# Performance work log

Hardware: AMD Instinct MI355X
Metric: run time of the kernel (lower is better)

## Reference

```python
import jax, jax.numpy as jnp
from jax import lax

D_MODEL = 1024
BATCH = 16
SEQ = 4096
DEPTH = 1
DEC_BATCH = 32
DEC_SEQ = 64
PAST_LEN = 2048

CHUNK = 64
D_HG = 512
HG_HEADS = 4
HG_DK = 128
HG_DV = 128
D_SW = 512
SW_HEADS = 8
SW_KV = 2
SW_GROUP = SW_HEADS // SW_KV
SW_HD = 64
WINDOW = 128
N_WIN = WINDOW // CHUNK
D_FF = 2816
D_IN = 4 * D_HG + (SW_HEADS + 2 * SW_KV) * SW_HD
N_MOD = 9
EPS = 1e-6


def rmsnorm(x, g):
    xf = x.astype(jnp.float32)
    y = xf * lax.rsqrt(jnp.mean(xf * xf, axis=-1, keepdims=True) + EPS)
    return (y * g.astype(jnp.float32)).astype(x.dtype)


def adaln(c, w, b):
    m = jax.nn.silu(c) @ w + b
    return jnp.split(m[:, None, :], N_MOD, axis=-1)


def modulate(x, g, shift, scale):
    return rmsnorm(x, g) * (1.0 + scale) + shift


def swiglu(h, w_up, w_down):
    gate, up = jnp.split(h @ w_up, 2, axis=-1)
    return (jax.nn.silu(gate) * up) @ w_down


def hgrn_lower_bound(lb_logits, layer):
    p = jax.nn.softmax(lb_logits.astype(jnp.float32), axis=0)
    return jnp.cumsum(p, axis=0)[layer]


def alibi_slopes():
    return jnp.exp2(-8.0 * jnp.arange(1, SW_HEADS + 1, dtype=jnp.float32) / SW_HEADS)


def in_projection(h, w_in, lb):
    lead = h.shape[:-1]
    o1 = 4 * D_HG
    o2 = o1 + SW_HEADS * SW_HD
    o3 = o2 + SW_KV * SW_HD
    q, f, i, og, sq, sk, sv = jnp.split(h @ w_in, [D_HG, 2 * D_HG, 3 * D_HG, o1, o2, o3], axis=-1)
    forget = lb + (1.0 - lb) * jax.nn.sigmoid(f.astype(jnp.float32))
    heads = lambda t, d: t.reshape(*lead, -1, d)
    hq = heads(jax.nn.silu(q.astype(jnp.float32)), HG_DK)
    hk = heads(1.0 - forget, HG_DK)
    hg = heads(jnp.log(forget), HG_DK)
    hv = heads(i.astype(jnp.float32), HG_DV)
    return hq, hk, hv, hg, heads(og, HG_DV), heads(sq, SW_HD), heads(sk, SW_HD), heads(sv, SW_HD)


def hgrn_chunk(S, q, k, v, g):
    L = q.shape[2]
    b = jnp.cumsum(g, axis=2)
    inter = jnp.einsum('bhtk,bhkv->bhtv', q * jnp.exp(b), S)
    causal = jnp.tril(jnp.ones((L, L), dtype=bool))
    diff = b[:, :, :, None, :] - b[:, :, None, :, :]
    decay = jnp.exp(jnp.where(causal[:, :, None], diff, -jnp.inf))
    A = jnp.einsum('bhtk,bhsk,bhtsk->bhts', q, k, decay)
    o = inter + jnp.einsum('bhts,bhsv->bhtv', A, v)
    b_last = b[:, :, -1:, :]
    S_new = jnp.exp(b_last[:, :, 0, :])[..., None] * S + jnp.einsum('bhsk,bhsv->bhkv', k * jnp.exp(b_last - b), v)
    return S_new, o


def hgrn_prompt(q, k, v, g):
    B, S_len = q.shape[:2]
    nc = S_len // CHUNK
    blocks = lambda t: t.reshape(B, nc, CHUNK, HG_HEADS, t.shape[-1]).transpose(1, 0, 3, 2, 4)
    S0 = jnp.zeros((B, HG_HEADS, HG_DK, HG_DV), jnp.float32)
    S_fin, o = lax.scan(lambda S, inp: hgrn_chunk(S, *inp), S0, (blocks(q), blocks(k), blocks(v), blocks(g)))
    o = o.transpose(1, 0, 3, 2, 4).reshape(B, S_len, HG_HEADS, HG_DV)
    return o, S_fin


def hgrn_readout(o, og, g_norm):
    y = rmsnorm(o, g_norm) * jax.nn.silu(og.astype(jnp.float32))
    return y.reshape(*o.shape[:-2], D_HG)


def sink_attention(q, k, v, q_pos, k_pos, k_valid, sinks):
    B, N, Lq = q.shape[:3]
    qg = q.reshape(B, N, Lq, SW_KV, SW_GROUP, SW_HD)
    s = jnp.einsum('bnqhgd,bnshd->bnhgqs', qg, k).astype(jnp.float32) * (SW_HD ** -0.5)
    slopes = alibi_slopes().reshape(SW_KV, SW_GROUP)
    dist = jnp.abs(q_pos[:, :, None] - k_pos[:, None, :]).astype(jnp.float32)
    s = s - slopes[None, None, :, :, None, None] * dist[None, :, None, None, :, :]
    s = jnp.where(k_valid[None, :, None, None, None, :], s, -jnp.inf)
    sink = sinks.astype(jnp.float32).reshape(SW_KV, SW_GROUP)[None, None, :, :, None, None]
    m = jnp.maximum(jnp.max(s, axis=-1, keepdims=True), sink)
    p = jnp.exp(s - m)
    p = p / (jnp.sum(p, axis=-1, keepdims=True) + jnp.exp(sink - m))
    o = jnp.einsum('bnhgqs,bnshd->bnqhgd', p.astype(v.dtype), v)
    return o.reshape(B, N, Lq, SW_HEADS * SW_HD)


def band_blocks(t):
    B, S_len = t.shape[:2]
    nc = S_len // CHUNK
    tp = jnp.pad(t, ((0, 0), (WINDOW, 0), (0, 0), (0, 0))).reshape(B, nc + N_WIN, CHUNK, SW_KV, SW_HD)
    return jnp.concatenate([tp[:, j:j + nc] for j in range(N_WIN + 1)], axis=2)


def mixer_prompt(h, w_in, lb, g_hgrn, sinks, w_out):
    B, S_len, _ = h.shape
    nc = S_len // CHUNK
    hq, hk, hv, hg, og, sq, sk, sv = in_projection(h, w_in, lb)
    o_hg, S_fin = hgrn_prompt(hq, hk, hv, hg)
    y_hg = hgrn_readout(o_hg, og, g_hgrn)
    q_pos = jnp.arange(nc)[:, None] * CHUNK + jnp.arange(CHUNK)[None, :]
    k_pos = jnp.arange(nc)[:, None] * CHUNK - WINDOW + jnp.arange((N_WIN + 1) * CHUNK)[None, :]
    y_sw = sink_attention(sq.reshape(B, nc, CHUNK, SW_HEADS, SW_HD), band_blocks(sk), band_blocks(sv),
                          q_pos, k_pos, k_pos >= 0, sinks).reshape(B, S_len, D_SW)
    out = jnp.concatenate([y_hg.astype(h.dtype), y_sw.astype(h.dtype)], axis=-1) @ w_out
    return out, S_fin, sk[:, -WINDOW:], sv[:, -WINDOW:]


def mixer_sample(h, S0, k_cache, v_cache, w_in, lb, g_hgrn, sinks, w_out):
    B, L, _ = h.shape
    hq, hk, hv, hg, og, sq, sk, sv = in_projection(h, w_in, lb)
    tr = lambda t: t.transpose(0, 2, 1, 3)
    S_new, o = hgrn_chunk(S0.astype(jnp.float32), tr(hq), tr(hk), tr(hv), tr(hg))
    y_hg = hgrn_readout(tr(o), og, g_hgrn)
    n_cache = k_cache.shape[1]
    k_all = jnp.concatenate([k_cache.astype(sk.dtype), sk], axis=1)
    v_all = jnp.concatenate([v_cache.astype(sv.dtype), sv], axis=1)
    q_pos = (n_cache + jnp.arange(L))[None, :]
    k_pos = jnp.arange(n_cache + L)[None, :]
    y_sw = sink_attention(sq.reshape(B, 1, L, SW_HEADS, SW_HD), k_all[:, None], v_all[:, None],
                          q_pos, k_pos, k_pos >= 0, sinks).reshape(B, L, D_SW)
    out = jnp.concatenate([y_hg.astype(h.dtype), y_sw.astype(h.dtype)], axis=-1) @ w_out
    return out, S_new, k_all[:, -WINDOW:], v_all[:, -WINDOW:]


def block(x, c, mix, w_ada, b_ada, g_ffn1, w_up1, w_down1, g_mix, g_ffn2, w_up2, w_down2):
    sh1, sc1, gt1, sh2, sc2, gt2, sh3, sc3, gt3 = adaln(c, w_ada, b_ada)
    x = x + 0.5 * gt1 * swiglu(modulate(x, g_ffn1, sh1, sc1), w_up1, w_down1)
    m, S_new, k_new, v_new = mix(modulate(x, g_mix, sh2, sc2))
    x = x + gt2 * m
    x = x + 0.5 * gt3 * swiglu(modulate(x, g_ffn2, sh3, sc3), w_up2, w_down2)
    return x, S_new, k_new, v_new


def setup_inputs(seed: int = 0) -> dict:
    key = jax.random.key(seed)
    ks = jax.random.split(key, 24)
    nrm = lambda k, shape, s=1.0: jax.random.normal(k, shape, jnp.float32) * s
    n_win = min(WINDOW, PAST_LEN)
    return {
        'x_prompt': nrm(ks[0], (BATCH, SEQ, D_MODEL)),
        'x_sample': nrm(ks[1], (DEC_BATCH, DEC_SEQ, D_MODEL)),
        'state_hgrn': nrm(ks[2], (DEPTH, DEC_BATCH, HG_HEADS, HG_DK, HG_DV), 0.5),
        'cache_k': nrm(ks[3], (DEPTH, DEC_BATCH, n_win, SW_KV, SW_HD)),
        'cache_v': nrm(ks[4], (DEPTH, DEC_BATCH, n_win, SW_KV, SW_HD)),
        'c_prompt': nrm(ks[5], (BATCH, D_MODEL)),
        'c_sample': nrm(ks[6], (DEC_BATCH, D_MODEL)),
        'w_ada': nrm(ks[7], (DEPTH, D_MODEL, N_MOD * D_MODEL), D_MODEL ** -0.5),
        'b_ada': nrm(ks[8], (DEPTH, N_MOD * D_MODEL), 0.01),
        'g_ffn1': 1.0 + nrm(ks[9], (DEPTH, D_MODEL), 0.02),
        'w_up1': nrm(ks[10], (DEPTH, D_MODEL, 2 * D_FF), D_MODEL ** -0.5),
        'w_down1': nrm(ks[11], (DEPTH, D_FF, D_MODEL), D_FF ** -0.5),
        'g_mix': 1.0 + nrm(ks[12], (DEPTH, D_MODEL), 0.02),
        'w_in': nrm(ks[13], (DEPTH, D_MODEL, D_IN), D_MODEL ** -0.5),
        'lb_logits': nrm(ks[14], (DEPTH + 1, D_HG), 0.1),
        'g_hgrn': 1.0 + nrm(ks[15], (DEPTH, HG_DV), 0.02),
        'sinks': nrm(ks[16], (DEPTH, SW_HEADS), 0.5),
        'w_out': nrm(ks[17], (DEPTH, D_MODEL, D_MODEL), D_MODEL ** -0.5),
        'g_ffn2': 1.0 + nrm(ks[18], (DEPTH, D_MODEL), 0.02),
        'w_up2': nrm(ks[19], (DEPTH, D_MODEL, 2 * D_FF), D_MODEL ** -0.5),
        'w_down2': nrm(ks[20], (DEPTH, D_FF, D_MODEL), D_FF ** -0.5),
        'g_final': 1.0 + nrm(ks[21], (D_MODEL,), 0.02),
    }


def reference(x_prompt, x_sample, state_hgrn, cache_k, cache_v, c_prompt, c_sample,
              w_ada, b_ada, g_ffn1, w_up1, w_down1, g_mix, w_in, lb_logits, g_hgrn, sinks,
              w_out, g_ffn2, w_up2, w_down2, g_final):
    xp, xs = x_prompt, x_sample
    sp_list, kp_list, vp_list, ss_list, ks_list, vs_list = [], [], [], [], [], []
    for l in range(DEPTH):
        lb = hgrn_lower_bound(lb_logits, l)
        ffn = (w_ada[l], b_ada[l], g_ffn1[l], w_up1[l], w_down1[l], g_mix[l], g_ffn2[l], w_up2[l], w_down2[l])
        mix_p = lambda h: mixer_prompt(h, w_in[l], lb, g_hgrn[l], sinks[l], w_out[l])
        mix_s = lambda h: mixer_sample(h, state_hgrn[l], cache_k[l], cache_v[l], w_in[l], lb, g_hgrn[l], sinks[l], w_out[l])
        xp, sp, kp, vp = block(xp, c_prompt, mix_p, *ffn)
        xs, ss, kss, vss = block(xs, c_sample, mix_s, *ffn)
        sp_list.append(sp); kp_list.append(kp); vp_list.append(vp)
        ss_list.append(ss); ks_list.append(kss); vs_list.append(vss)
    y_prompt = rmsnorm(xp, g_final)
    y_sample = rmsnorm(xs, g_final)
    new_state_hgrn_prompt = jnp.stack(sp_list)
    new_cache_k_prompt = jnp.stack(kp_list)
    new_cache_v_prompt = jnp.stack(vp_list)
    new_state_hgrn_sample = jnp.stack(ss_list)
    new_cache_k_sample = jnp.stack(ks_list)
    new_cache_v_sample = jnp.stack(vs_list)
    return (y_prompt, y_sample, new_state_hgrn_prompt, new_cache_k_prompt, new_cache_v_prompt, new_state_hgrn_sample, new_cache_k_sample, new_cache_v_sample)
```

## Files before the change

kernel.hip:

```cpp
#include <hip/hip_runtime.h>
#include <hip/hip_cooperative_groups.h>
#include <cstdio>
namespace cg = cooperative_groups;

#ifndef MK_LAUNCHES
#define MK_LAUNCHES 1
#endif

#define LAS __attribute__((address_space(3)))
typedef unsigned short bf16_t;
typedef short bf16x8 __attribute__((ext_vector_type(8)));
typedef float f32x4 __attribute__((ext_vector_type(4)));
typedef unsigned u32x4 __attribute__((ext_vector_type(4)));
typedef unsigned u32x2 __attribute__((ext_vector_type(2)));

constexpr int TP = 65536, TS = 2048, T = TP + TS, DM = 1024, DFF = 2816, DIN = 2816, NB = 48, NMOD = 9216;
constexpr int LDS_BYTES = 131072 + 8192;
constexpr int NPHASE = 12;

constexpr size_t O_Y = 0, O_STP = (size_t)T * DM, O_CKP = O_STP + 16 * 4 * 16384, O_CVP = O_CKP + 16 * 16384, O_STS = O_CVP + 16 * 16384,
                 O_CKS = O_STS + 32 * 4 * 16384, O_CVS = O_CKS + 32 * 16384;
constexpr size_t W_UP1 = 0, W_DN1 = W_UP1 + (size_t)2 * DFF * DM * 2, W_IN = W_DN1 + (size_t)DM * DFF * 2, W_OUT = W_IN + (size_t)DIN * DM * 2,
                 W_UP2 = W_OUT + (size_t)DM * DM * 2, W_DN2 = W_UP2 + (size_t)2 * DFF * DM * 2, W_MOD = W_DN2 + (size_t)DM * DFF * 2,
                 W_ZERO = W_MOD + (size_t)NB * NMOD * 4, W_H = W_ZERO + 65536, W_BIG = W_H + (size_t)T * DM * 2;
constexpr size_t Z_Q = 0, Z_K = Z_Q + (size_t)T * 512 * 2, Z_V = Z_K + (size_t)T * 512 * 2, Z_OG = Z_V + (size_t)T * 512 * 2, Z_SQ = Z_OG + (size_t)T * 512 * 2,
                 Z_G = Z_SQ + (size_t)T * 512 * 2, Z_SK = Z_G + (size_t)T * 512 * 4, Z_SV = Z_SK + (size_t)T * 128 * 2, Z_END = Z_SV + (size_t)T * 128 * 2;
constexpr size_t WS_NEED = W_BIG + Z_END;

struct Params {
    const float *x_p, *x_s, *state, *cache_k, *cache_v, *c_p, *c_s, *w_ada, *b_ada, *g_ffn1, *w_up1, *w_down1, *g_mix, *w_in, *lb_logits, *g_hgrn, *sinks, *w_out,
        *g_ffn2, *w_up2, *w_down2, *g_final;
    float* out;
    unsigned char* ws;
    int ph_lo, ph_hi;
};

typedef float f32x2 __attribute__((ext_vector_type(2)));
typedef __bf16 bf16x2_t __attribute__((ext_vector_type(2)));
__device__ __forceinline__ unsigned cvt_pk_bf16(float lo, float hi) { const f32x2 v = {lo, hi}; return __builtin_bit_cast(unsigned, __builtin_convertvector(v, bf16x2_t)); }
__device__ __forceinline__ float bf_lo(unsigned w) { return __uint_as_float(w << 16); }
__device__ __forceinline__ float bf_hi(unsigned w) { return __uint_as_float(w & 0xffff0000u); }
__device__ __forceinline__ float bf2f(bf16_t b) { return __uint_as_float(((unsigned)b) << 16); }
// ... 205 lines not shown
                bf16_t* z = (bf16_t*)(big + (bj ? Z_SV : Z_SK));
#pragma unroll
                for (int ai = 0; ai < 2; ++ai) {
                    float* cp = nullptr;
                    if (u.pm < 256) { if ((u.pm & 15) == 15 && ai == 1) cp = out + (bj ? O_CVP : O_CKP) + (size_t)(u.pm >> 4) * 16384 + (size_t)(wr * 64) * 128; }
                    else cp = out + (bj ? O_CVS : O_CKS) + (size_t)((u.pm - 256) * 4 + ai * 2 + wr) * 16384 + (size_t)64 * 128;
#pragma unroll
                    for (int m = 0; m < 4; ++m) {
                        const size_t row = (size_t)(row0 + ai * 128 + m * 16);
                        store8(z + row * 128 + cw, acc[ai][bj][m][0], acc[ai][bj][m][1]);
                        if (cp) { float* q = cp + (size_t)(m * 16 + fr) * 128 + cw; *(f32x4*)q = acc[ai][bj][m][0]; *(f32x4*)(q + 4) = acc[ai][bj][m][1]; }
                    }
                }
            }
        } else {
            const bool isq = pn < 2;
            const size_t zoff = pn < 2 ? Z_Q : (pn < 6 ? Z_V : (pn < 8 ? Z_OG : Z_SQ));
            const int cbase = (pn & 1) * 256;
            bf16_t* z = (bf16_t*)(big + zoff);
#pragma unroll
            for (int bj = 0; bj < 2; ++bj)
#pragma unroll
                for (int ai = 0; ai < 2; ++ai)
#pragma unroll
                    for (int m = 0; m < 4; ++m) {
                        const size_t row = (size_t)(row0 + ai * 128 + m * 16);
                        f32x4 a = acc[ai][bj][m][0], b = acc[ai][bj][m][1];
                        if (isq) {
#pragma unroll
                            for (int j = 0; j < 4; ++j) { a[j] = fsilu(a[j]); b[j] = fsilu(b[j]); }
                        }
// ... 78 lines not shown
    for (int t = blockIdx.x; t < 5184; t += gridDim.x) {
        if (t < 1408) cvt_tile(p.w_up1, (bf16_t*)(p.ws + W_UP1), DM, 2 * DFF, 1, t, tl);
        else if (t < 2112) cvt_tile(p.w_down1, (bf16_t*)(p.ws + W_DN1), DFF, DM, 0, t - 1408, tl);
        else if (t < 2816) cvt_tile(p.w_in, (bf16_t*)(p.ws + W_IN), DM, DIN, 0, t - 2112, tl);
        else if (t < 3072) cvt_tile(p.w_out, (bf16_t*)(p.ws + W_OUT), DM, DM, 0, t - 2816, tl);
        else if (t < 4480) cvt_tile(p.w_up2, (bf16_t*)(p.ws + W_UP2), DM, 2 * DFF, 1, t - 3072, tl);
        else cvt_tile(p.w_down2, (bf16_t*)(p.ws + W_DN2), DFF, DM, 0, t - 4480, tl);
    }
}

__device__ __forceinline__ float wave_sum(float v) {
#pragma unroll
    for (int o = 32; o > 0; o >>= 1) v += __shfl_xor(v, o);
    return v;
}
__device__ __forceinline__ void norm_mod_phase(const float* xa, const float* xb, const float* gvec, const float* mod, int shift_idx, int scale_idx, bf16_t* h) {
    const int wid = threadIdx.x >> 6, lane = threadIdx.x & 63;
    for (int row = blockIdx.x * 8 + wid; row < T; row += gridDim.x * 8) {
        const float* src = row < TP ? xa + (size_t)row * DM : xb + (size_t)(row - TP) * DM;
        const float* mrow = mod + (size_t)batch_of_row(row) * NMOD;
        f32x4 v[4];
#pragma unroll
        for (int i = 0; i < 2; ++i) { v[2 * i] = *(const f32x4*)(src + i * 512 + lane * 8); v[2 * i + 1] = *(const f32x4*)(src + i * 512 + lane * 8 + 4); }
        float ss = 0.f;
#pragma unroll
        for (int i = 0; i < 4; ++i) ss += v[i][0] * v[i][0] + v[i][1] * v[i][1] + v[i][2] * v[i][2] + v[i][3] * v[i][3];
        ss = wave_sum(ss);
        const float rstd = rsqrtf(ss * (1.0f / DM) + 1e-6f);
#pragma unroll
        for (int i = 0; i < 2; ++i) {
            const int c0 = i * 512 + lane * 8;
            float y[8];
#pragma unroll
            for (int q = 0; q < 2; ++q) {
                const f32x4 g = *(const f32x4*)(gvec + c0 + 4 * q), sc = *(const f32x4*)(mrow + scale_idx * DM + c0 + 4 * q), sh = *(const f32x4*)(mrow + shift_idx * DM + c0 + 4 * q);
#pragma unroll
                for (int j = 0; j < 4; ++j) y[4 * q + j] = v[2 * i + q][j] * rstd * g[j] * (1.0f + sc[j]) + sh[j];
            }
            u32x4 w; w.x = cvt_pk_bf16(y[0], y[1]); w.y = cvt_pk_bf16(y[2], y[3]); w.z = cvt_pk_bf16(y[4], y[5]); w.w = cvt_pk_bf16(y[6], y[7]);
            *(u32x4*)(h + (size_t)row * DM + c0) = w;
        }
    }
}
__device__ __forceinline__ void final_norm_phase(float* x, const float* gvec) {
    const int wid = threadIdx.x >> 6, lane = threadIdx.x & 63;
    for (int row = blockIdx.x * 8 + wid; row < T; row += gridDim.x * 8) {
        float* src = x + (size_t)row * DM;
        f32x4 v[4];
#pragma unroll
        for (int i = 0; i < 4; ++i) v[i] = *(const f32x4*)(src + i * 256 + lane * 4);
        float ss = 0.f;
#pragma unroll
        for (int i = 0; i < 4; ++i) ss += v[i][0] * v[i][0] + v[i][1] * v[i][1] + v[i][2] * v[i][2] + v[i][3] * v[i][3];
        ss = wave_sum(ss);
        const float rstd = rsqrtf(ss * (1.0f / DM) + 1e-6f);
#pragma unroll
        for (int i = 0; i < 4; ++i) { const f32x4 g = *(const f32x4*)(gvec + i * 256 + lane * 4); *(f32x4*)(src + i * 256 + lane * 4) = v[i] * rstd * g; }
    }
}

constexpr int HG_QS = 0, HG_KS = 17408, HG_KT = 34816, HG_VT = 53248, HG_AS = 71680, HG_ST = 80896, HG_DEC = 115712, HG_TOT = 116224, HG_SSQ = 118272;
__device__ __forceinline__ f32x4 mfma16(bf16x8 a, bf16x8 b, f32x4 c) { return __builtin_amdgcn_mfma_f32_16x16x32_bf16(a, b, c, 0, 0, 0); }

__device__ __forceinline__ void hgrn_unit(const Params& p, int row0, int nc, int h, const float* S0, float* Sout, LAS unsigned char* lds) {
    const unsigned char* big = p.ws + W_BIG;
    const bf16_t* zq = (const bf16_t*)(big + Z_Q); const bf16_t* zk = (const bf16_t*)(big + Z_K); const bf16_t* zv = (const bf16_t*)(big + Z_V);
    const bf16_t* zog = (const bf16_t*)(big + Z_OG); const float* zg = (const float*)(big + Z_G);
    bf16_t* ymix = (bf16_t*)(p.ws + W_H);
    LAS bf16_t* Qs = (LAS bf16_t*)(lds + HG_QS); LAS bf16_t* Ks = (LAS bf16_t*)(lds + HG_KS); LAS bf16_t* Kt = (LAS bf16_t*)(lds + HG_KT);
    LAS bf16_t* Vt = (LAS bf16_t*)(lds + HG_VT); LAS bf16_t* As = (LAS bf16_t*)(lds + HG_AS); LAS bf16_t* St = (LAS bf16_t*)(lds + HG_ST);
    LAS float* dec = (LAS float*)(lds + HG_DEC); LAS float* tot = (LAS float*)(lds + HG_TOT); LAS float* ssq = (LAS float*)(lds + HG_SSQ);
    const int tid = threadIdx.x, wid = __builtin_amdgcn_readfirstlane(tid >> 6), lane = tid & 63, fr = lane & 15, fq = lane >> 4;
    const int sg = wid >> 1, kc0 = (wid & 1) << 6, kcol = kc0 + lane;
    const int ttile = wid & 3, half = wid >> 2;
    const int vs = lane, v8 = wid;
    const unsigned lo_e = (unsigned)lane, lo_v = (unsigned)lane * 512u;

    __syncthreads();
    f32x4 Sacc[8];
#pragma unroll
    for (int vt = 0; vt < 8; ++vt) {
        {
// ... 2 lines not shown
            Sacc[vt] = (f32x4){sp[so], sp[so + 128], sp[so + 256], sp[so + 384]};
        }
        u32x2 w; w.x = cvt_pk_bf16(Sacc[vt][0], Sacc[vt][1]); w.y = cvt_pk_bf16(Sacc[vt][2], Sacc[vt][3]);
        *(LAS u32x2*)(St + (16 * vt + fr) * 136 + 16 * wid + 4 * fq) = w;
    }
    float gg[16]; bf16_t qq[16], kk[16]; u32x4 vv[2];
    {
        const size_t ub = ((size_t)row0 + 16 * sg) * 512 + h * 128 + kc0;
        const float* gp = zg + ub; const bf16_t* qp = zq + ub; const bf16_t* kp = zk + ub;
#pragma unroll
        for (int i = 0; i < 16; ++i) { gg[i] = gp[i * 512 + lo_e]; qq[i] = qp[i * 512 + lo_e]; kk[i] = kp[i * 512 + lo_e]; }
        const bf16_t* vp = zv + (size_t)row0 * 512 + h * 128 + v8 * 8;
#pragma unroll
        for (int i = 0; i < 2; ++i) vv[i] = *(const u32x4*)(vp + i * 64 + lo_v);
    }
    for (int c = 0; c < nc; ++c) {
        const size_t rowc = (size_t)row0 + (size_t)c * 64;
#pragma unroll
        for (int i = 1; i < 16; ++i) gg[i] += gg[i - 1];
        tot[sg * 128 + kcol] = gg[15];
        __syncthreads();
        {
            const float t0 = tot[kcol], t1 = tot[128 + kcol], t2 = tot[256 + kcol], t3 = tot[384 + kcol];
            const float off = (sg > 0 ? t0 : 0.f) + (sg > 1 ? t1 : 0.f) + (sg > 2 ? t2 : 0.f);
            const float blast = (t0 + t1) + (t2 + t3);
            const float edec = __expf(blast);
            if (sg == 0) dec[kcol] = edec;
            unsigned kt[8];
#pragma unroll
            for (int i = 0; i < 16; i += 2) {
                float kt2[2];
#pragma unroll
                for (int j = 0; j < 2; ++j) {
                    const float bb = off + gg[i + j];
                    const float eb = __expf(bb), einv = __expf(-bb);
                    const float qf = bf2f(qq[i + j]) * eb, kh = bf2f(kk[i + j]) * einv;
                    kt2[j] = kh * edec;
                    const int s = 16 * sg + i + j;
                    Qs[s * 136 + kcol] = (bf16_t)(cvt_pk_bf16(qf, 0.f) & 0xffffu);
                    Ks[s * 136 + kcol] = (bf16_t)(cvt_pk_bf16(kh, 0.f) & 0xffffu);
                }
                kt[i >> 1] = cvt_pk_bf16(kt2[0], kt2[1]);
            }
            *(LAS u32x4*)(Kt + kcol * 72 + 16 * sg) = (u32x4){kt[0], kt[1], kt[2], kt[3]};
            *(LAS u32x4*)(Kt + kcol * 72 + 16 * sg + 8) = (u32x4){kt[4], kt[5], kt[6], kt[7]};
#pragma unroll
            for (int i = 0; i < 2; ++i) {
                const int vb = (v8 + 8 * i) * 8;
#pragma unroll
                for (int j = 0; j < 4; ++j) { const unsigned w = vv[i][j]; Vt[(vb + 2 * j) * 72 + vs] = (bf16_t)(w & 0xffffu); Vt[(vb + 2 * j + 1) * 72 + vs] = (bf16_t)(w >> 16); }
            }
        }
        {
            const size_t rown = (size_t)row0 + (size_t)(c + 1 < nc ? c + 1 : c) * 64;
            const size_t ub = (rown + 16 * sg) * 512 + h * 128 + kc0;
            const float* gp = zg + ub; const bf16_t* qp = zq + ub; const bf16_t* kp = zk + ub;
#pragma unroll
            for (int i = 0; i < 16; ++i) { gg[i] = gp[i * 512 + lo_e]; qq[i] = qp[i * 512 + lo_e]; kk[i] = kp[i * 512 + lo_e]; }
// ... 52 lines not shown
            for (int k2 = 0; k2 < 2; ++k2) Ktf[k2] = *(const LAS bf16x8*)(Kt + (16 * wid + fr) * 72 + 32 * k2 + 8 * fq);
#pragma unroll
            for (int vt = 0; vt < 8; ++vt) {
                f32x4 s = Sacc[vt] * dk;
#pragma unroll
                for (int k2 = 0; k2 < 2; ++k2) { const bf16x8 Vf = *(const LAS bf16x8*)(Vt + (16 * vt + fr) * 72 + 32 * k2 + 8 * fq); s = mfma16(Ktf[k2], Vf, s); }
                Sacc[vt] = s;
            }
        }
        __syncthreads();
#pragma unroll
        for (int vt = 0; vt < 8; ++vt) {
            u32x2 w; w.x = cvt_pk_bf16(Sacc[vt][0], Sacc[vt][1]); w.y = cvt_pk_bf16(Sacc[vt][2], Sacc[vt][3]);
            *(LAS u32x2*)(St + (16 * vt + fr) * 136 + 16 * wid + 4 * fq) = w;
        }
        {
            const float tots = ssq[trow * 2] + ssq[trow * 2 + 1];
            const float r = rsqrtf(tots * (1.0f / 128.0f) + 1e-6f);
#pragma unroll
            for (int i = 0; i < 4; ++i) {
                const f32x4 gn = *(const f32x4*)(p.g_hgrn + 16 * (4 * half + i) + 4 * fq);
                const float o0 = Oacc[i][0] * r * gn[0] * fsilu(bf_lo(og[i].x)), o1 = Oacc[i][1] * r * gn[1] * fsilu(bf_hi(og[i].x));
                const float o2 = Oacc[i][2] * r * gn[2] * fsilu(bf_lo(og[i].y)), o3 = Oacc[i][3] * r * gn[3] * fsilu(bf_hi(og[i].y));
                u32x2 w; w.x = cvt_pk_bf16(o0, o1); w.y = cvt_pk_bf16(o2, o3);
                *(u32x2*)(ymix + (rowc + 16 * ttile) * DM + h * 128 + 64 * half + 16 * i + ((unsigned)fr * 1024u + 4u * fq)) = w;
            }
        }
    }
#pragma unroll
    for (int vt = 0; vt < 8; ++vt)
#pragma unroll
        for (int r = 0; r < 4; ++r) Sout[(size_t)(16 * wid + 4 * fq + r) * 128 + 16 * vt + fr] = Sacc[vt][r];
    __syncthreads();
}

constexpr int AT_KS = 0, AT_VT = 27648;
__device__ __forceinline__ void attn_unit(const Params& p, int a, LAS unsigned char* lds) {
    const unsigned char* big = p.ws + W_BIG;
    const bf16_t* zsq = (const bf16_t*)(big + Z_SQ); const bf16_t* zsk = (const bf16_t*)(big + Z_SK); const bf16_t* zsv = (const bf16_t*)(big + Z_SV);
    bf16_t* ymix = (bf16_t*)(p.ws + W_H);
    LAS bf16_t* Ks = (LAS bf16_t*)(lds + AT_KS); LAS bf16_t* Vt = (LAS bf16_t*)(lds + AT_VT);
    const int tid = threadIdx.x, wid = tid >> 6, lane = tid & 63, fr = lane & 15, fq = lane >> 4;
    int kvh, jb0; size_t row0; bool sample; int sb = 0, bb = 0, cc = 0;
    if (a < 2048) { bb = a >> 7; cc = (a >> 1) & 63; kvh = a & 1; row0 = (size_t)bb * 4096 + (size_t)cc * 64; jb0 = cc >= 2 ? 0 : 2 - cc; sample = false; }
    else { const int s2 = a - 2048; sb = s2 >> 1; kvh = s2 & 1; row0 = (size_t)TP + (size_t)sb * 64; jb0 = 0; sample = true; }
    __syncthreads();
    for (int jb = jb0; jb < 3; ++jb) {
// ... 64 lines not shown
                    union { u32x4 u; bf16x8 b; } vf;
                    const u32x2 lo = *(const LAS u32x2*)(Vt + (16 * dt + fr) * 200 + 32 * k6 + 4 * fq), hi = *(const LAS u32x2*)(Vt + (16 * dt + fr) * 200 + 32 * k6 + 16 + 4 * fq);
                    vf.u = (u32x4){lo.x, lo.y, hi.x, hi.y};
                    o[dt] = mfma16(vf.b, pf.b, o[dt]);
                }
            }
        }
#pragma unroll
        for (int dt = 0; dt < 4; ++dt) {
            u32x2 w; w.x = cvt_pk_bf16(o[dt][0] * rl, o[dt][1] * rl); w.y = cvt_pk_bf16(o[dt][2] * rl, o[dt][3] * rl);
            *(u32x2*)(ymix + (row0 + t) * DM + 512 + hh * 64 + 16 * dt + 4 * fq) = w;
        }
    }
}

__device__ __forceinline__ void mixer_phase(const Params& p, LAS unsigned char* lds) {
    if (blockIdx.x < 64) {
        const int u = blockIdx.x, b = u >> 2, h = u & 3;
#ifndef NO_HGRN
        hgrn_unit(p, b * 4096, 64, h, (const float*)(p.ws + W_ZERO), p.out + O_STP + (size_t)u * 16384, lds);
#endif
    } else {
        const int nb = gridDim.x - 64;
        for (int it = blockIdx.x - 64; it < 128 + 2112; it += nb) {
#ifndef NO_HGRN
            if (it < 128) { const int sb = it >> 2, h = it & 3; hgrn_unit(p, TP + sb * 64, 1, h, p.state + (size_t)it * 16384, p.out + O_STS + (size_t)it * 16384, lds); }
#else
            if (it < 128) {}
#endif
#ifndef NO_ATTN
            else attn_unit(p, it - 128, lds);
#endif
        }
    }
}

__global__ void __launch_bounds__(512, 2) mk_fwd(Params p) {
    extern __shared__ __attribute__((aligned(16))) unsigned char lds_raw[];
    LAS unsigned char* lds = (LAS unsigned char*)lds_raw;
    cg::grid_group grid = cg::this_grid();
    float* mod = (float*)(p.ws + W_MOD);
    bf16_t* hbuf = (bf16_t*)(p.ws + W_H);
    bf16_t* hidden = (bf16_t*)(p.ws + W_BIG);
    float* xres = p.out + O_Y;
    pg8::StaticOrder so;
#ifndef PH_MASK
#define PH_MASK 0xFFF
#endif
#define PHASE_BEGIN(i) if (((PH_MASK >> (i)) & 1) && p.ph_lo <= (i) && (i) < p.ph_hi) { if ((i) > p.ph_lo) grid.sync();
#define PHASE_END }
    PHASE_BEGIN(0) phase0(p, lds); PHASE_END
    PHASE_BEGIN(1) norm_mod_phase(p.x_p, p.x_s, p.g_ffn1, mod, 0, 1, hbuf); PHASE_END
    PHASE_BEGIN(2) { so.init(T, 2 * DFF, gridDim.x, blockIdx.x); pg8::Gemm g{hbuf, (const bf16_t*)(p.ws + W_UP1), T, 2 * DFF, DM}; EpiSwiglu e{hidden}; pg8::gemm_phase(lds, g, so, e); } PHASE_END
    PHASE_BEGIN(3) { so.init(T, DM, gridDim.x, blockIdx.x); pg8::Gemm g{hidden, (const bf16_t*)(p.ws + W_DN1), T, DM, DFF}; EpiResid e{p.x_p, p.x_s, xres, mod + 2 * DM, 0.5f}; pg8::gemm_phase(lds, g, so, e); } PHASE_END
    PHASE_BEGIN(4) norm_mod_phase(xres, xres + (size_t)TP * DM, p.g_mix, mod, 3, 4, hbuf); PHASE_END
    PHASE_BEGIN(5) { so.init(T, DIN, gridDim.x, blockIdx.x); pg8::Gemm g{hbuf, (const bf16_t*)(p.ws + W_IN), T, DIN, DM}; EpiInproj e{p.ws + W_BIG, p.lb_logits, p.out}; pg8::gemm_phase(lds, g, so, e); } PHASE_END
    PHASE_BEGIN(6) mixer_phase(p, lds); PHASE_END
    PHASE_BEGIN(7) { so.init(T, DM, gridDim.x, blockIdx.x); pg8::Gemm g{hbuf, (const bf16_t*)(p.ws + W_OUT), T, DM, DM}; EpiResid e{xres, xres + (size_t)TP * DM, xres, mod + 5 * DM, 1.0f}; pg8::gemm_phase(lds, g, so, e); } PHASE_END
    PHASE_BEGIN(8) norm_mod_phase(xres, xres + (size_t)TP * DM, p.g_ffn2, mod, 6, 7, hbuf); PHASE_END
    PHASE_BEGIN(9) { so.init(T, 2 * DFF, gridDim.x, blockIdx.x); pg8::Gemm g{hbuf, (const bf16_t*)(p.ws + W_UP2), T, 2 * DFF, DM}; EpiSwiglu e{hidden}; pg8::gemm_phase(lds, g, so, e); } PHASE_END
    PHASE_BEGIN(10) { so.init(T, DM, gridDim.x, blockIdx.x); pg8::Gemm g{hidden, (const bf16_t*)(p.ws + W_DN2), T, DM, DFF}; EpiResid e{xres, xres + (size_t)TP * DM, xres, mod + 8 * DM, 0.5f}; pg8::gemm_phase(lds, g, so, e); } PHASE_END
    PHASE_BEGIN(11) final_norm_phase(xres, p.g_final); PHASE_END
}

extern "C" void kernel_launch(void* const* d_in, const int* in_sizes, int n_in, void* d_out, int out_size, void* d_ws, size_t ws_size, hipStream_t stream) {
    static int grid_blocks = 0;
    if (!grid_blocks) {
        int dev = 0, cus = 0, per_cu = 0;
        hipGetDevice(&dev);
        hipDeviceGetAttribute(&cus, hipDeviceAttributeMultiprocessorCount, dev);
        hipFuncSetAttribute((const void*)mk_fwd, hipFuncAttributeMaxDynamicSharedMemorySize, LDS_BYTES);
        hipOccupancyMaxActiveBlocksPerMultiprocessor(&per_cu, (const void*)mk_fwd, 512, LDS_BYTES);
        if (per_cu < 1) per_cu = 1;
        grid_blocks = cus * per_cu;
        if (grid_blocks > 256) grid_blocks = 256;
        if (ws_size < WS_NEED) fprintf(stderr, "kernel_launch: workspace too small: %zu < %zu\n", ws_size, (size_t)WS_NEED);
    }
// ... 14 lines not shown
```

Measured before the change: 4.139 ms.

## Split prompt HGRN recurrence into four parallel segments with a state-fixup pass

The prompt HGRN recurrence used to run as 64 long sequential units, one per batch-head pair, each covering 64 chunks. It is now split into 256 units of 16 chunks each, which run from zero state and save the per-segment end state and cumulative decay. A new phase then carries the true incoming state into segments 1-3 through an extra MFMA correction on decay-scaled queries, and applies norm and gating. That phase also handles attention and sample HGRN work. The output-gate SiLU moves into the in-projection epilogue, and the norm phases now process two rows per wave iteration. In exchange the change adds a grid sync, more workspace, extra global reads and writes of Q and partial outputs, and uses bf16 for the rescaled queries, which may affect precision.

```diff
diff --git a/kernel.hip b/kernel.hip
--- a/kernel.hip
+++ b/kernel.hip
@@ -16,7 +16,7 @@
 
 constexpr int TP = 65536, TS = 2048, T = TP + TS, DM = 1024, DFF = 2816, DIN = 2816, NB = 48, NMOD = 9216;
 constexpr int LDS_BYTES = 131072 + 8192;
-constexpr int NPHASE = 12;
+constexpr int NPHASE = 13;
 
 constexpr size_t O_Y = 0, O_STP = (size_t)T * DM, O_CKP = O_STP + 16 * 4 * 16384, O_CVP = O_CKP + 16 * 16384, O_STS = O_CVP + 16 * 16384,
                  O_CKS = O_STS + 32 * 4 * 16384, O_CVS = O_CKS + 32 * 16384;
@@ -25,7 +25,7 @@
                  W_ZERO = W_MOD + (size_t)NB * NMOD * 4, W_H = W_ZERO + 65536, W_BIG = W_H + (size_t)T * DM * 2;
 constexpr size_t Z_Q = 0, Z_K = Z_Q + (size_t)T * 512 * 2, Z_V = Z_K + (size_t)T * 512 * 2, Z_OG = Z_V + (size_t)T * 512 * 2, Z_SQ = Z_OG + (size_t)T * 512 * 2,
                  Z_G = Z_SQ + (size_t)T * 512 * 2, Z_SK = Z_G + (size_t)T * 512 * 4, Z_SV = Z_SK + (size_t)T * 128 * 2, Z_END = Z_SV + (size_t)T * 128 * 2;
-constexpr size_t WS_NEED = W_BIG + Z_END;
+constexpr size_t W_SSEG = W_BIG + Z_END, W_DSEG = W_SSEG + (size_t)64 * 4 * 16384 * 4, WS_NEED = W_DSEG + (size_t)64 * 4 * 128 * 4;
 
 struct Params {
     const float *x_p, *x_s, *state, *cache_k, *cache_v, *c_p, *c_s, *w_ada, *b_ada, *g_ffn1, *w_up1, *w_down1, *g_mix, *w_in, *lb_logits, *g_hgrn, *sinks, *w_out,
@@ -261,7 +261,7 @@
                 }
             }
         } else {
-            const bool isq = pn < 2;
+            const bool isq = pn < 2 || pn == 6 || pn == 7;
             const size_t zoff = pn < 2 ? Z_Q : (pn < 6 ? Z_V : (pn < 8 ? Z_OG : Z_SQ));
             const int cbase = (pn & 1) * 256;
             bf16_t* z = (bf16_t*)(big + zoff);
@@ -370,58 +370,68 @@
     for (int o = 32; o > 0; o >>= 1) v += __shfl_xor(v, o);
     return v;
 }
+__device__ __forceinline__ void norm_mod_row(const f32x4 (&v)[4], const float* gvec, const float* mrow, int shift_idx, int scale_idx, bf16_t* hrow, int lane) {
+    float ss = 0.f;
+#pragma unroll
+    for (int i = 0; i < 4; ++i) ss += v[i][0] * v[i][0] + v[i][1] * v[i][1] + v[i][2] * v[i][2] + v[i][3] * v[i][3];
+    ss = wave_sum(ss);
+    const float rstd = rsqrtf(ss * (1.0f / DM) + 1e-6f);
+#pragma unroll
+    for (int i = 0; i < 2; ++i) {
+        const int c0 = i * 512 + lane * 8;
+        float y[8];
+#pragma unroll
+        for (int q = 0; q < 2; ++q) {
+            const f32x4 g = *(const f32x4*)(gvec + c0 + 4 * q), sc = *(const f32x4*)(mrow + scale_idx * DM + c0 + 4 * q), sh = *(const f32x4*)(mrow + shift_idx * DM + c0 + 4 * q);
+#pragma unroll
+            for (int j = 0; j < 4; ++j) y[4 * q + j] = v[2 * i + q][j] * rstd * g[j] * (1.0f + sc[j]) + sh[j];
+        }
+        u32x4 w; w.x = cvt_pk_bf16(y[0], y[1]); w.y = cvt_pk_bf16(y[2], y[3]); w.z = cvt_pk_bf16(y[4], y[5]); w.w = cvt_pk_bf16(y[6], y[7]);
+        *(u32x4*)(hrow + c0) = w;
+    }
+}
 __device__ __forceinline__ void norm_mod_phase(const float* xa, const float* xb, const float* gvec, const float* mod, int shift_idx, int scale_idx, bf16_t* h) {
-    const int wid = threadIdx.x >> 6, lane = threadIdx.x & 63;
-    for (int row = blockIdx.x * 8 + wid; row < T; row += gridDim.x * 8) {
-        const float* src = row < TP ? xa + (size_t)row * DM : xb + (size_t)(row - TP) * DM;
-        const float* mrow = mod + (size_t)batch_of_row(row) * NMOD;
-        f32x4 v[4];
-#pragma unroll
-        for (int i = 0; i < 2; ++i) { v[2 * i] = *(const f32x4*)(src + i * 512 + lane * 8); v[2 * i + 1] = *(const f32x4*)(src + i * 512 + lane * 8 + 4); }
-        float ss = 0.f;
-#pragma unroll
-        for (int i = 0; i < 4; ++i) ss += v[i][0] * v[i][0] + v[i][1] * v[i][1] + v[i][2] * v[i][2] + v[i][3] * v[i][3];
-        ss = wave_sum(ss);
-        const float rstd = rsqrtf(ss * (1.0f / DM) + 1e-6f);
-#pragma unroll
-        for (int i = 0; i < 2; ++i) {
-            const int c0 = i * 512 + lane * 8;
-            float y[8];
-#pragma unroll
-            for (int q = 0; q < 2; ++q) {
-                const f32x4 g = *(const f32x4*)(gvec + c0 + 4 * q), sc = *(const f32x4*)(mrow + scale_idx * DM + c0 + 4 * q), sh = *(const f32x4*)(mrow + shift_idx * DM + c0 + 4 * q);
-#pragma unroll
-                for (int j = 0; j < 4; ++j) y[4 * q + j] = v[2 * i + q][j] * rstd * g[j] * (1.0f + sc[j]) + sh[j];
-            }
-            u32x4 w; w.x = cvt_pk_bf16(y[0], y[1]); w.y = cvt_pk_bf16(y[2], y[3]); w.z = cvt_pk_bf16(y[4], y[5]); w.w = cvt_pk_bf16(y[6], y[7]);
-            *(u32x4*)(h + (size_t)row * DM + c0) = w;
-        }
+    const int wid = threadIdx.x >> 6, lane = threadIdx.x & 63, stride = gridDim.x * 8;
+    for (int row = blockIdx.x * 8 + wid; row < T; row += 2 * stride) {
+        const int row2 = row + stride; const bool has2 = row2 < T; const int r2 = has2 ? row2 : row;
+        const float* s1 = row < TP ? xa + (size_t)row * DM : xb + (size_t)(row - TP) * DM;
+        const float* s2 = r2 < TP ? xa + (size_t)r2 * DM : xb + (size_t)(r2 - TP) * DM;
+        f32x4 v1[4], v2[4];
+#pragma unroll
+        for (int i = 0; i < 2; ++i) { v1[2 * i] = *(const f32x4*)(s1 + i * 512 + lane * 8); v1[2 * i + 1] = *(const f32x4*)(s1 + i * 512 + lane * 8 + 4); }
+#pragma unroll
+        for (int i = 0; i < 2; ++i) { v2[2 * i] = *(const f32x4*)(s2 + i * 512 + lane * 8); v2[2 * i + 1] = *(const f32x4*)(s2 + i * 512 + lane * 8 + 4); }
+        norm_mod_row(v1, gvec, mod + (size_t)batch_of_row(row) * NMOD, shift_idx, scale_idx, h + (size_t)row * DM, lane);
+        if (has2) norm_mod_row(v2, gvec, mod + (size_t)batch_of_row(r2) * NMOD, shift_idx, scale_idx, h + (size_t)r2 * DM, lane);
     }
 }
 __device__ __forceinline__ void final_norm_phase(float* x, const float* gvec) {
-    const int wid = threadIdx.x >> 6, lane = threadIdx.x & 63;
-    for (int row = blockIdx.x * 8 + wid; row < T; row += gridDim.x * 8) {
-        float* src = x + (size_t)row * DM;
-        f32x4 v[4];
-#pragma unroll
-        for (int i = 0; i < 4; ++i) v[i] = *(const f32x4*)(src + i * 256 + lane * 4);
-        float ss = 0.f;
-#pragma unroll
-        for (int i = 0; i < 4; ++i) ss += v[i][0] * v[i][0] + v[i][1] * v[i][1] + v[i][2] * v[i][2] + v[i][3] * v[i][3];
-        ss = wave_sum(ss);
-        const float rstd = rsqrtf(ss * (1.0f / DM) + 1e-6f);
-#pragma unroll
-        for (int i = 0; i < 4; ++i) { const f32x4 g = *(const f32x4*)(gvec + i * 256 + lane * 4); *(f32x4*)(src + i * 256 + lane * 4) = v[i] * rstd * g; }
+    const int wid = threadIdx.x >> 6, lane = threadIdx.x & 63, stride = gridDim.x * 8;
+    for (int row = blockIdx.x * 8 + wid; row < T; row += 2 * stride) {
+        const int row2 = row + stride; const bool has2 = row2 < T; const int r2 = has2 ? row2 : row;
+        float* s1 = x + (size_t)row * DM; float* s2 = x + (size_t)r2 * DM;
+        f32x4 v1[4], v2[4];
+#pragma unroll
+        for (int i = 0; i < 4; ++i) v1[i] = *(const f32x4*)(s1 + i * 256 + lane * 4);
+#pragma unroll
+        for (int i = 0; i < 4; ++i) v2[i] = *(const f32x4*)(s2 + i * 256 + lane * 4);
+        float ss1 = 0.f, ss2 = 0.f;
+#pragma unroll
+        for (int i = 0; i < 4; ++i) { ss1 += v1[i][0] * v1[i][0] + v1[i][1] * v1[i][1] + v1[i][2] * v1[i][2] + v1[i][3] * v1[i][3]; ss2 += v2[i][0] * v2[i][0] + v2[i][1] * v2[i][1] + v2[i][2] * v2[i][2] + v2[i][3] * v2[i][3]; }
+        ss1 = wave_sum(ss1); ss2 = wave_sum(ss2);
+        const float r1 = rsqrtf(ss1 * (1.0f / DM) + 1e-6f), r2s = rsqrtf(ss2 * (1.0f / DM) + 1e-6f);
+#pragma unroll
+        for (int i = 0; i < 4; ++i) { const f32x4 g = *(const f32x4*)(gvec + i * 256 + lane * 4); *(f32x4*)(s1 + i * 256 + lane * 4) = v1[i] * r1 * g; if (has2) *(f32x4*)(s2 + i * 256 + lane * 4) = v2[i] * r2s * g; }
     }
 }
 
 constexpr int HG_QS = 0, HG_KS = 17408, HG_KT = 34816, HG_VT = 53248, HG_AS = 71680, HG_ST = 80896, HG_DEC = 115712, HG_TOT = 116224, HG_SSQ = 118272;
 __device__ __forceinline__ f32x4 mfma16(bf16x8 a, bf16x8 b, f32x4 c) { return __builtin_amdgcn_mfma_f32_16x16x32_bf16(a, b, c, 0, 0, 0); }
 
-__device__ __forceinline__ void hgrn_unit(const Params& p, int row0, int nc, int h, const float* S0, float* Sout, LAS unsigned char* lds) {
-    const unsigned char* big = p.ws + W_BIG;
-    const bf16_t* zq = (const bf16_t*)(big + Z_Q); const bf16_t* zk = (const bf16_t*)(big + Z_K); const bf16_t* zv = (const bf16_t*)(big + Z_V);
-    const bf16_t* zog = (const bf16_t*)(big + Z_OG); const float* zg = (const float*)(big + Z_G);
+__device__ __forceinline__ void hgrn_unit(const Params& p, int row0, int nc, int h, const float* S0, float* Sout, int mode, float* Dout, LAS unsigned char* lds) {
+    unsigned char* big = p.ws + W_BIG;
+    bf16_t* zq = (bf16_t*)(big + Z_Q); const bf16_t* zk = (const bf16_t*)(big + Z_K); const bf16_t* zv = (const bf16_t*)(big + Z_V);
+    const bf16_t* zog = (const bf16_t*)(big + Z_OG); float* zg = (float*)(big + Z_G);
     bf16_t* ymix = (bf16_t*)(p.ws + W_H);
     LAS bf16_t* Qs = (LAS bf16_t*)(lds + HG_QS); LAS bf16_t* Ks = (LAS bf16_t*)(lds + HG_KS); LAS bf16_t* Kt = (LAS bf16_t*)(lds + HG_KT);
     LAS bf16_t* Vt = (LAS bf16_t*)(lds + HG_VT); LAS bf16_t* As = (LAS bf16_t*)(lds + HG_AS); LAS bf16_t* St = (LAS bf16_t*)(lds + HG_ST);
@@ -454,6 +464,7 @@
 #pragma unroll
         for (int i = 0; i < 2; ++i) vv[i] = *(const u32x4*)(vp + i * 64 + lo_v);
     }
+    float ecum = 1.0f;
     for (int c = 0; c < nc; ++c) {
         const size_t rowc = (size_t)row0 + (size_t)c * 64;
 #pragma unroll
@@ -479,9 +490,11 @@
                     const int s = 16 * sg + i + j;
                     Qs[s * 136 + kcol] = (bf16_t)(cvt_pk_bf16(qf, 0.f) & 0xffffu);
                     Ks[s * 136 + kcol] = (bf16_t)(cvt_pk_bf16(kh, 0.f) & 0xffffu);
+                    if (mode) (zq + (rowc + 16 * sg) * 512 + h * 128 + kc0)[(i + j) * 512 + lo_e] = (bf16_t)(cvt_pk_bf16(qf * ecum, 0.f) & 0xffffu);
                 }
                 kt[i >> 1] = cvt_pk_bf16(kt2[0], kt2[1]);
             }
+            ecum *= edec;
             *(LAS u32x4*)(Kt + kcol * 72 + 16 * sg) = (u32x4){kt[0], kt[1], kt[2], kt[3]};
             *(LAS u32x4*)(Kt + kcol * 72 + 16 * sg + 8) = (u32x4){kt[4], kt[5], kt[6], kt[7]};
 #pragma unroll
@@ -564,23 +577,99 @@
             u32x2 w; w.x = cvt_pk_bf16(Sacc[vt][0], Sacc[vt][1]); w.y = cvt_pk_bf16(Sacc[vt][2], Sacc[vt][3]);
             *(LAS u32x2*)(St + (16 * vt + fr) * 136 + 16 * wid + 4 * fq) = w;
         }
-        {
+        if (mode == 0) {
             const float tots = ssq[trow * 2] + ssq[trow * 2 + 1];
             const float r = rsqrtf(tots * (1.0f / 128.0f) + 1e-6f);
 #pragma unroll
             for (int i = 0; i < 4; ++i) {
                 const f32x4 gn = *(const f32x4*)(p.g_hgrn + 16 * (4 * half + i) + 4 * fq);
-                const float o0 = Oacc[i][0] * r * gn[0] * fsilu(bf_lo(og[i].x)), o1 = Oacc[i][1] * r * gn[1] * fsilu(bf_hi(og[i].x));
-                const float o2 = Oacc[i][2] * r * gn[2] * fsilu(bf_lo(og[i].y)), o3 = Oacc[i][3] * r * gn[3] * fsilu(bf_hi(og[i].y));
+                const float o0 = Oacc[i][0] * r * gn[0] * bf_lo(og[i].x), o1 = Oacc[i][1] * r * gn[1] * bf_hi(og[i].x);
+                const float o2 = Oacc[i][2] * r * gn[2] * bf_lo(og[i].y), o3 = Oacc[i][3] * r * gn[3] * bf_hi(og[i].y);
                 u32x2 w; w.x = cvt_pk_bf16(o0, o1); w.y = cvt_pk_bf16(o2, o3);
                 *(u32x2*)(ymix + (rowc + 16 * ttile) * DM + h * 128 + 64 * half + 16 * i + ((unsigned)fr * 1024u + 4u * fq)) = w;
             }
+        } else {
+#pragma unroll
+            for (int i = 0; i < 4; ++i) *(f32x4*)(zg + (rowc + 16 * ttile) * 512 + h * 128 + 64 * half + 16 * i + ((unsigned)fr * 512u + 4u * fq)) = Oacc[i];
         }
     }
 #pragma unroll
     for (int vt = 0; vt < 8; ++vt)
 #pragma unroll
         for (int r = 0; r < 4; ++r) Sout[(size_t)(16 * wid + 4 * fq + r) * 128 + 16 * vt + fr] = Sacc[vt][r];
+    if (Dout && sg == 0) Dout[kcol] = ecum;
+    __syncthreads();
+}
+
+__device__ __forceinline__ void hgrn_fix_unit(const Params& p, int bh, int seg, LAS unsigned char* lds) {
+    const unsigned char* big = p.ws + W_BIG;
+    const bf16_t* zq = (const bf16_t*)(big + Z_Q); const bf16_t* zog = (const bf16_t*)(big + Z_OG); const float* zg = (const float*)(big + Z_G);
+    const float* sseg = (const float*)(p.ws + W_SSEG) + (size_t)bh * 4 * 16384; const float* dseg = (const float*)(p.ws + W_DSEG) + (size_t)bh * 4 * 128;
+    bf16_t* ymix = (bf16_t*)(p.ws + W_H);
+    LAS bf16_t* St = (LAS bf16_t*)(lds + HG_ST); LAS float* ssq = (LAS float*)(lds + HG_SSQ);
+    const int tid = threadIdx.x, wid = __builtin_amdgcn_readfirstlane(tid >> 6), lane = tid & 63, fr = lane & 15, fq = lane >> 4;
+    const int ttile = wid & 3, half = wid >> 2, trow = 16 * ttile + fr, h = bh & 3;
+    const size_t row0 = (size_t)(bh >> 2) * 4096 + (size_t)seg * 1024;
+    __syncthreads();
+    {
+        f32x4 S[8];
+        const unsigned so = (unsigned)fq * 512u + fr;
+#pragma unroll
+        for (int vt = 0; vt < 8; ++vt) { const float* sp = sseg + (size_t)(16 * wid) * 128 + 16 * vt; S[vt] = (f32x4){sp[so], sp[so + 128], sp[so + 256], sp[so + 384]}; }
+        for (int j = 1; j <= seg; ++j) {
+            if (j == seg && seg != 3) break;
+            const f32x4 d = *(const f32x4*)(dseg + j * 128 + 16 * wid + 4 * fq);
+            if (j == seg) {
+                float* so_ = p.out + O_STP + (size_t)bh * 16384;
+#pragma unroll
+                for (int vt = 0; vt < 8; ++vt) { const float* sp = sseg + (size_t)j * 16384 + (size_t)(16 * wid) * 128 + 16 * vt; float* op = so_ + (size_t)(16 * wid) * 128 + 16 * vt;
+                    op[so] = d[0] * S[vt][0] + sp[so]; op[so + 128] = d[1] * S[vt][1] + sp[so + 128]; op[so + 256] = d[2] * S[vt][2] + sp[so + 256]; op[so + 384] = d[3] * S[vt][3] + sp[so + 384]; }
+            } else {
+#pragma unroll
+                for (int vt = 0; vt < 8; ++vt) { const float* sp = sseg + (size_t)j * 16384 + (size_t)(16 * wid) * 128 + 16 * vt;
+                    S[vt] = (f32x4){d[0] * S[vt][0] + sp[so], d[1] * S[vt][1] + sp[so + 128], d[2] * S[vt][2] + sp[so + 256], d[3] * S[vt][3] + sp[so + 384]}; }
+            }
+        }
+#pragma unroll
+        for (int vt = 0; vt < 8; ++vt) { u32x2 w; w.x = cvt_pk_bf16(S[vt][0], S[vt][1]); w.y = cvt_pk_bf16(S[vt][2], S[vt][3]); *(LAS u32x2*)(St + (16 * vt + fr) * 136 + 16 * wid + 4 * fq) = w; }
+    }
+    __syncthreads();
+    bf16x8 Sf[4][4];
+#pragma unroll
+    for (int i = 0; i < 4; ++i)
+#pragma unroll
+        for (int k4 = 0; k4 < 4; ++k4) Sf[i][k4] = *(const LAS bf16x8*)(St + (16 * (4 * half + i) + fr) * 136 + 32 * k4 + 8 * fq);
+    f32x4 gn[4];
+#pragma unroll
+    for (int i = 0; i < 4; ++i) gn[i] = *(const f32x4*)(p.g_hgrn + 16 * (4 * half + i) + 4 * fq);
+    const unsigned lo_q = (unsigned)fr * 512u + 8u * fq, lo_o = (unsigned)fr * 512u + 4u * fq;
+    for (int c = 0; c < 16; ++c) {
+        const size_t rowt = row0 + (size_t)c * 64 + 16 * ttile;
+        bf16x8 Qf[4]; f32x4 acc[4]; u32x2 og[4];
+#pragma unroll
+        for (int k4 = 0; k4 < 4; ++k4) Qf[k4] = *(const bf16x8*)(zq + rowt * 512 + h * 128 + 32 * k4 + lo_q);
+#pragma unroll
+        for (int i = 0; i < 4; ++i) { acc[i] = *(const f32x4*)(zg + rowt * 512 + h * 128 + 64 * half + 16 * i + lo_o); og[i] = *(const u32x2*)(zog + rowt * 512 + h * 128 + 64 * half + 16 * i + lo_o); }
+        float sq = 0.f;
+#pragma unroll
+        for (int i = 0; i < 4; ++i) {
+#pragma unroll
+            for (int k4 = 0; k4 < 4; ++k4) acc[i] = mfma16(Sf[i][k4], Qf[k4], acc[i]);
+            sq += acc[i][0] * acc[i][0] + acc[i][1] * acc[i][1] + acc[i][2] * acc[i][2] + acc[i][3] * acc[i][3];
+        }
+        sq += __shfl_xor(sq, 16); sq += __shfl_xor(sq, 32);
+        LAS float* sp = ssq + (c & 1) * 128;
+        if (fq == 0) sp[trow * 2 + half] = sq;
+        __syncthreads();
+        const float r = rsqrtf((sp[trow * 2] + sp[trow * 2 + 1]) * (1.0f / 128.0f) + 1e-6f);
+#pragma unroll
+        for (int i = 0; i < 4; ++i) {
+            const float o0 = acc[i][0] * r * gn[i][0] * bf_lo(og[i].x), o1 = acc[i][1] * r * gn[i][1] * bf_hi(og[i].x);
+            const float o2 = acc[i][2] * r * gn[i][2] * bf_lo(og[i].y), o3 = acc[i][3] * r * gn[i][3] * bf_hi(og[i].y);
+            u32x2 w; w.x = cvt_pk_bf16(o0, o1); w.y = cvt_pk_bf16(o2, o3);
+            *(u32x2*)(ymix + rowt * DM + h * 128 + 64 * half + 16 * i + ((unsigned)fr * 1024u + 4u * fq)) = w;
+        }
+    }
     __syncthreads();
 }
 
@@ -675,24 +764,18 @@
     }
 }
 
-__device__ __forceinline__ void mixer_phase(const Params& p, LAS unsigned char* lds) {
-    if (blockIdx.x < 64) {
-        const int u = blockIdx.x, b = u >> 2, h = u & 3;
-#ifndef NO_HGRN
-        hgrn_unit(p, b * 4096, 64, h, (const float*)(p.ws + W_ZERO), p.out + O_STP + (size_t)u * 16384, lds);
-#endif
-    } else {
-        const int nb = gridDim.x - 64;
-        for (int it = blockIdx.x - 64; it < 128 + 2112; it += nb) {
-#ifndef NO_HGRN
-            if (it < 128) { const int sb = it >> 2, h = it & 3; hgrn_unit(p, TP + sb * 64, 1, h, p.state + (size_t)it * 16384, p.out + O_STS + (size_t)it * 16384, lds); }
-#else
-            if (it < 128) {}
-#endif
-#ifndef NO_ATTN
-            else attn_unit(p, it - 128, lds);
-#endif
-        }
+__device__ __forceinline__ void mixer_phase_a(const Params& p, LAS unsigned char* lds) {
+    for (int u = blockIdx.x; u < 256; u += gridDim.x) {
+        const int bh = u >> 2, seg = u & 3, b = bh >> 2, h = bh & 3;
+        hgrn_unit(p, b * 4096 + seg * 1024, 16, h, (const float*)(p.ws + W_ZERO), (float*)(p.ws + W_SSEG) + (size_t)u * 16384, seg ? 1 : 0,
+                  (float*)(p.ws + W_DSEG) + (size_t)u * 128, lds);
+    }
+}
+__device__ __forceinline__ void mixer_phase_b(const Params& p, LAS unsigned char* lds) {
+    for (int it = blockIdx.x; it < 192 + 2112 + 128; it += gridDim.x) {
+        if (it < 192) hgrn_fix_unit(p, it / 3, 1 + it % 3, lds);
+        else if (it < 192 + 2112) attn_unit(p, it - 192, lds);
+        else { const int su = it - 192 - 2112, sb = su >> 2, h = su & 3; hgrn_unit(p, TP + sb * 64, 1, h, p.state + (size_t)su * 16384, p.out + O_STS + (size_t)su * 16384, 0, nullptr, lds); }
     }
 }
 
@@ -706,7 +789,7 @@
     float* xres = p.out + O_Y;
     pg8::StaticOrder so;
 #ifndef PH_MASK
-#define PH_MASK 0xFFF
+#define PH_MASK 0x1FFF
 #endif
 #define PHASE_BEGIN(i) if (((PH_MASK >> (i)) & 1) && p.ph_lo <= (i) && (i) < p.ph_hi) { if ((i) > p.ph_lo) grid.sync();
 #define PHASE_END }
@@ -716,12 +799,13 @@
     PHASE_BEGIN(3) { so.init(T, DM, gridDim.x, blockIdx.x); pg8::Gemm g{hidden, (const bf16_t*)(p.ws + W_DN1), T, DM, DFF}; EpiResid e{p.x_p, p.x_s, xres, mod + 2 * DM, 0.5f}; pg8::gemm_phase(lds, g, so, e); } PHASE_END
     PHASE_BEGIN(4) norm_mod_phase(xres, xres + (size_t)TP * DM, p.g_mix, mod, 3, 4, hbuf); PHASE_END
     PHASE_BEGIN(5) { so.init(T, DIN, gridDim.x, blockIdx.x); pg8::Gemm g{hbuf, (const bf16_t*)(p.ws + W_IN), T, DIN, DM}; EpiInproj e{p.ws + W_BIG, p.lb_logits, p.out}; pg8::gemm_phase(lds, g, so, e); } PHASE_END
-    PHASE_BEGIN(6) mixer_phase(p, lds); PHASE_END
-    PHASE_BEGIN(7) { so.init(T, DM, gridDim.x, blockIdx.x); pg8::Gemm g{hbuf, (const bf16_t*)(p.ws + W_OUT), T, DM, DM}; EpiResid e{xres, xres + (size_t)TP * DM, xres, mod + 5 * DM, 1.0f}; pg8::gemm_phase(lds, g, so, e); } PHASE_END
-    PHASE_BEGIN(8) norm_mod_phase(xres, xres + (size_t)TP * DM, p.g_ffn2, mod, 6, 7, hbuf); PHASE_END
-    PHASE_BEGIN(9) { so.init(T, 2 * DFF, gridDim.x, blockIdx.x); pg8::Gemm g{hbuf, (const bf16_t*)(p.ws + W_UP2), T, 2 * DFF, DM}; EpiSwiglu e{hidden}; pg8::gemm_phase(lds, g, so, e); } PHASE_END
-    PHASE_BEGIN(10) { so.init(T, DM, gridDim.x, blockIdx.x); pg8::Gemm g{hidden, (const bf16_t*)(p.ws + W_DN2), T, DM, DFF}; EpiResid e{xres, xres + (size_t)TP * DM, xres, mod + 8 * DM, 0.5f}; pg8::gemm_phase(lds, g, so, e); } PHASE_END
-    PHASE_BEGIN(11) final_norm_phase(xres, p.g_final); PHASE_END
+    PHASE_BEGIN(6) mixer_phase_a(p, lds); PHASE_END
+    PHASE_BEGIN(7) mixer_phase_b(p, lds); PHASE_END
+    PHASE_BEGIN(8) { so.init(T, DM, gridDim.x, blockIdx.x); pg8::Gemm g{hbuf, (const bf16_t*)(p.ws + W_OUT), T, DM, DM}; EpiResid e{xres, xres + (size_t)TP * DM, xres, mod + 5 * DM, 1.0f}; pg8::gemm_phase(lds, g, so, e); } PHASE_END
+    PHASE_BEGIN(9) norm_mod_phase(xres, xres + (size_t)TP * DM, p.g_ffn2, mod, 6, 7, hbuf); PHASE_END
+    PHASE_BEGIN(10) { so.init(T, 2 * DFF, gridDim.x, blockIdx.x); pg8::Gemm g{hbuf, (const bf16_t*)(p.ws + W_UP2), T, 2 * DFF, DM}; EpiSwiglu e{hidden}; pg8::gemm_phase(lds, g, so, e); } PHASE_END
+    PHASE_BEGIN(11) { so.init(T, DM, gridDim.x, blockIdx.x); pg8::Gemm g{hidden, (const bf16_t*)(p.ws + W_DN2), T, DM, DFF}; EpiResid e{xres, xres + (size_t)TP * DM, xres, mod + 8 * DM, 0.5f}; pg8::gemm_phase(lds, g, so, e); } PHASE_END
+    PHASE_BEGIN(12) final_norm_phase(xres, p.g_final); PHASE_END
 }
 
 extern "C" void kernel_launch(void* const* d_in, const int* in_sizes, int n_in, void* d_out, int out_size, void* d_ws, size_t ws_size, hipStream_t stream) {
```

Result: faster. 4.035 ms (-2.5%).
